# Kernel optimization log

Hardware: AMD Instinct MI355X
Metric: run time of the kernel (lower is better)

Reference implementation:

```python
import math
import jax
import jax.numpy as jnp
from jax import lax

D_MODEL = 1024
BATCH = 4
SEQ = 8192
DEPTH = 4

GRID_W = 64
CTX_LEN = 256
N_MIXERS = 3
N_GDN_LAYERS = (DEPTH + 2) // 3
N_LRU_LAYERS = (DEPTH + 1) // 3
N_HG_LAYERS = DEPTH // 3
EPS = 1e-6
CONV_W = 4
CONV_PAD = (2, 1)
FFN_HIDDEN = -(-(8 * D_MODEL) // (3 * 256)) * 256

GDN_HEADS = 8
GDN_DK = 128
GDN_DV = 128
GDN_CHUNK = 64
GDN_QKV = GDN_HEADS * (2 * GDN_DK + GDN_DV)
GDN_Z = GDN_HEADS * GDN_DV
GDN_IN = GDN_QKV + GDN_Z + 4 * GDN_HEADS

LRU_WIDTH = D_MODEL
LRU_BLOCKS = 8
LRU_BW = LRU_WIDTH // LRU_BLOCKS
LRU_C = 8.0

HG_HEADS = 8
HG_DK = 128
HG_DV = D_MODEL // HG_HEADS
HG_CHUNK = 64
HG_QK = HG_HEADS * HG_DK
HG_V = HG_HEADS * HG_DV
HG_IN = 3 * HG_QK + 2 * HG_V


def rmsnorm(x, w):
    xf = x.astype(jnp.float32)
    y = xf * lax.rsqrt(jnp.mean(xf * xf, axis=-1, keepdims=True) + EPS)
    return (y * w.astype(jnp.float32)).astype(x.dtype)


def l2norm(x):
    xf = x.astype(jnp.float32)
    return xf * lax.rsqrt(jnp.sum(xf * xf, axis=-1, keepdims=True) + EPS)


def modulate(h, shift, scale):
    return h * (1.0 + scale) + shift


def short_conv(x, w, b=None):
    L = x.shape[1]
    xp = jnp.pad(x, ((0, 0), CONV_PAD, (0, 0)))
    y = xp[:, 0:L] * w[0]
    for j in range(1, CONV_W):
        y = y + xp[:, j:j + L] * w[j]
    return y if b is None else y + b


def to_heads(t, n_heads):
    bsz, L, _ = t.shape
    return t.reshape(bsz, L, n_heads, -1).transpose(0, 2, 1, 3)


def flip(t, rev, axis):
    return jnp.flip(t, axis=axis) if rev else t


def to_scan_order(h, col):
    if not col:
        return h
    bsz, L, d = h.shape
    rows = L // GRID_W
    return h.reshape(bsz, rows, GRID_W, d).transpose(0, 2, 1, 3).reshape(bsz, L, d)


def from_scan_order(h, col):
    if not col:
        return h
    bsz, L, d = h.shape
    rows = L // GRID_W
    return h.reshape(bsz, GRID_W, rows, d).transpose(0, 2, 1, 3).reshape(bsz, L, d)


def gated_head_norm(o, z, w):
    bsz, nh, L, dv = o.shape
    y = rmsnorm(o.transpose(0, 2, 1, 3), w) * jax.nn.silu(z.reshape(bsz, L, nh, dv).astype(jnp.float32))
    return y.reshape(bsz, L, nh * dv).astype(z.dtype)


def swiglu(h, w1, w3, w2):
    return (jax.nn.silu(h @ w1) * (h @ w3)) @ w2


def gated_delta_rule(q, k, v, g, beta, s0):
    bsz, nh, L, dk = q.shape
    dv = v.shape[-1]
    C = GDN_CHUNK
    n = L // C
    q, k = (t.astype(jnp.float32).reshape(bsz, nh, n, C, dk) for t in (q, k))
    v = v.astype(jnp.float32).reshape(bsz, nh, n, C, dv)
    g, beta = (t.astype(jnp.float32).reshape(bsz, nh, n, C) for t in (g, beta))
    gcum = jnp.cumsum(g, axis=-1)
    incl = jnp.tril(jnp.ones((C, C), dtype=bool))
    strict = jnp.tril(jnp.ones((C, C), dtype=bool), -1)
    decay = jnp.exp(jnp.where(incl, gcum[..., :, None] - gcum[..., None, :], -jnp.inf))
    kb = k * beta[..., None]
    lmat = jnp.where(strict, jnp.einsum('bhnid,bhnjd->bhnij', kb, k) * decay, 0.0)
    eye = jnp.eye(C, dtype=jnp.float32)
    t_inv = lax.linalg.triangular_solve(eye + lmat, jnp.broadcast_to(eye, lmat.shape),
                                        left_side=True, lower=True, unit_diagonal=True)
    u = t_inv @ (v * beta[..., None])
    w = t_inv @ (kb * jnp.exp(gcum)[..., None])
    a_qk = jnp.einsum('bhnid,bhnjd->bhnij', q, k) * decay
    glast = gcum[..., -1]
    q_dec = q * jnp.exp(gcum)[..., None]
    k_dec = k * jnp.exp(glast[..., None] - gcum)[..., None]
    xs = tuple(jnp.moveaxis(t, 2, 0) for t in (q_dec, k_dec, u, w, a_qk, jnp.exp(glast)))

    def step(s, inp):
        qd, kd, uc, wc, aqk, dl = inp
        v_new = uc - wc @ s
        o = qd @ s + aqk @ v_new
        s = s * dl[..., None, None] + jnp.swapaxes(kd, -1, -2) @ v_new
        return s, o

    s_fin, o = lax.scan(step, s0, xs)
    return jnp.moveaxis(o, 0, 2).reshape(bsz, nh, L, dv), s_fin


def gdn_project(h, w_in, conv_w, a_log, dt_bias):
    bsz, L, _ = h.shape
    p = h @ w_in
    qkv = jax.nn.silu(short_conv(p[..., :GDN_QKV], conv_w))
    z = p[..., GDN_QKV:GDN_QKV + GDN_Z]
    ab = p[..., GDN_QKV + GDN_Z:].astype(jnp.float32).reshape(bsz, L, 2, 2, GDN_HEADS)
    hk = GDN_HEADS * GDN_DK
    q = l2norm(to_heads(qkv[..., :hk], GDN_HEADS)) * (GDN_DK ** -0.5)
    k = l2norm(to_heads(qkv[..., hk:2 * hk], GDN_HEADS))
    v = to_heads(qkv[..., 2 * hk:], GDN_HEADS).astype(jnp.float32)
    g = -jnp.exp(a_log.astype(jnp.float32)) * jax.nn.softplus(ab[:, :, 0] + dt_bias.astype(jnp.float32))
    beta = jax.nn.sigmoid(ab[:, :, 1])
    return q, k, v, g.transpose(2, 0, 3, 1), beta.transpose(2, 0, 3, 1), z


def gdn_mixer(hc, hl, w_in, conv_w, a_log, dt_bias, norm_w, w_out, need_ctx):
    qc, kc, vc, gam_c, bet_c, zc = gdn_project(hc, w_in, conv_w, a_log, dt_bias)
    ql, kl, vl, gam_l, bet_l, zl = gdn_project(hl, w_in, conv_w, a_log, dt_bias)
    s0 = jnp.zeros((hc.shape[0], GDN_HEADS, GDN_DK, GDN_DV), jnp.float32)
    o_c, o_l = [], []
    for d in range(2):
        rev = d == 1
        oc, s_ctx = gated_delta_rule(*[flip(t, rev, 2) for t in (qc, kc, vc, gam_c[d], bet_c[d])], s0)
        ol, _ = gated_delta_rule(*[flip(t, rev, 2) for t in (ql, kl, vl, gam_l[d], bet_l[d])], s_ctx)
        o_c.append(flip(oc, rev, 2))
        o_l.append(flip(ol, rev, 2))
    out_l = gated_head_norm(o_l[0] + o_l[1], zl, norm_w) @ w_out
    out_c = gated_head_norm(o_c[0] + o_c[1], zc, norm_w) @ w_out if need_ctx else None
    return out_c, out_l


def linear_scan(log_a, b, h0):
    def combine(e1, e2):
        la1, b1 = e1
        la2, b2 = e2
        return la1 + la2, jnp.exp(la2) * b1 + b2
    la_cum, h = lax.associative_scan(combine, (log_a, b), axis=1)
    h = h + jnp.exp(la_cum) * h0[:, None, :]
    return h, h[:, -1]


def lru_gates(xr, w_r, b_r, w_i, b_i, lam):
    bsz, L, _ = xr.shape
    xf = xr.astype(jnp.float32)
    xb = xf.reshape(bsz, L, LRU_BLOCKS, LRU_BW)
    r = jax.nn.sigmoid(jnp.einsum('blgi,gij->blgj', xb, w_r.astype(jnp.float32)).reshape(bsz, L, LRU_WIDTH) + b_r)
    ig = jax.nn.sigmoid(jnp.einsum('blgi,gij->blgj', xb, w_i.astype(jnp.float32)).reshape(bsz, L, LRU_WIDTH) + b_i)
    log_a = -LRU_C * r * jax.nn.softplus(-lam.astype(jnp.float32))
    b = jnp.sqrt(-jnp.expm1(2.0 * log_a)) * (ig * xf)
    return log_a, b


def rglru_mixer(hc, hl, w_in, conv_w, conv_b, w_r, b_r, w_i, b_i, lam, w_out, need_ctx):
    def branches(h):
        p = h @ w_in
        return jax.nn.gelu(p[..., :LRU_WIDTH]), short_conv(p[..., LRU_WIDTH:], conv_w, conv_b)
    gate_c, xc = branches(hc)
    gate_l, xl = branches(hl)
    h0 = jnp.zeros((hc.shape[0], LRU_WIDTH), jnp.float32)
    h_c, h_l = [], []
    for d in range(2):
        rev = d == 1
        la, b = lru_gates(xc, w_r[d], b_r[d], w_i[d], b_i[d], lam[d])
        yc, s_ctx = linear_scan(flip(la, rev, 1), flip(b, rev, 1), h0)
        la, b = lru_gates(xl, w_r[d], b_r[d], w_i[d], b_i[d], lam[d])
        yl, _ = linear_scan(flip(la, rev, 1), flip(b, rev, 1), s_ctx)
        h_c.append(flip(yc, rev, 1))
        h_l.append(flip(yl, rev, 1))
    out_l = (gate_l * (h_l[0] + h_l[1]).astype(hl.dtype)) @ w_out
    out_c = (gate_c * (h_c[0] + h_c[1]).astype(hc.dtype)) @ w_out if need_ctx else None
    return out_c, out_l


def gla_chunk(q, k, log_f, v, s0):
    bsz, nh, L, dk = q.shape
    dv = v.shape[-1]
    C = HG_CHUNK
    n = L // C
    q, k, log_f = (t.reshape(bsz, nh, n, C, dk) for t in (q, k, log_f))
    v = v.reshape(bsz, nh, n, C, dv)
    gcum = jnp.cumsum(log_f, axis=-2)
    ref = gcum[..., C // 2:C // 2 + 1, :]
    incl = jnp.tril(jnp.ones((C, C), dtype=bool))
    scores = jnp.einsum('bhnid,bhnjd->bhnij', q * jnp.exp(gcum - ref), k * jnp.exp(ref - gcum))
    o_intra = jnp.where(incl, scores, 0.0) @ v
    glast = gcum[..., -1, :]
    upd = jnp.einsum('bhncd,bhnce->bhnde', k * jnp.exp(glast[..., None, :] - gcum), v)

    def step(s, inp):
        dl, u = inp
        return s * dl[..., :, None] + u, s

    s_fin, s_prev = lax.scan(step, s0, (jnp.moveaxis(jnp.exp(glast), 2, 0), jnp.moveaxis(upd, 2, 0)))
    o_inter = jnp.einsum('bhncd,bhnde->bhnce', q * jnp.exp(gcum), jnp.moveaxis(s_prev, 0, 2))
    return (o_intra + o_inter).reshape(bsz, nh, L, dv), s_fin


def hgrn2_project(h, w_in, lb):
    p = h @ w_in
    q = to_heads(jax.nn.silu(p[..., :HG_QK]), HG_HEADS).astype(jnp.float32)
    v = to_heads(p[..., 3 * HG_QK:3 * HG_QK + HG_V], HG_HEADS).astype(jnp.float32)
    z = p[..., 3 * HG_QK + HG_V:]
    keys, logfs = [], []
    for d in range(2):
        f = lb + (1.0 - lb) * jax.nn.sigmoid(p[..., (1 + d) * HG_QK:(2 + d) * HG_QK].astype(jnp.float32))
        keys.append(to_heads(1.0 - f, HG_HEADS))
        logfs.append(to_heads(jnp.log(f), HG_HEADS))
    return q, v, z, keys, logfs


def hgrn2_mixer(hc, hl, w_in, lb, norm_w, w_out, need_ctx):
    qc, vc, zc, kc, fc = hgrn2_project(hc, w_in, lb)
    ql, vl, zl, kl, fl = hgrn2_project(hl, w_in, lb)
    s0 = jnp.zeros((hc.shape[0], HG_HEADS, HG_DK, HG_DV), jnp.float32)
    o_c, o_l = [], []
    for d in range(2):
        rev = d == 1
        oc, s_ctx = gla_chunk(*[flip(t, rev, 2) for t in (qc, kc[d], fc[d], vc)], s0)
        ol, _ = gla_chunk(*[flip(t, rev, 2) for t in (ql, kl[d], fl[d], vl)], s_ctx)
        o_c.append(flip(oc, rev, 2))
        o_l.append(flip(ol, rev, 2))
    out_l = gated_head_norm(o_l[0] + o_l[1], zl, norm_w) @ w_out
    out_c = gated_head_norm(o_c[0] + o_c[1], zc, norm_w) @ w_out if need_ctx else None
    return out_c, out_l


def setup_inputs(seed: int = 0) -> dict:
    key = jax.random.key(seed)
    keys = iter(jax.random.split(key, 48))
    f32 = jnp.float32

    def normal(shape, scale=1.0):
        return scale * jax.random.normal(next(keys), shape, f32)

    def dense(shape, fan_in, scale=1.0):
        return normal(shape, scale * fan_in ** -0.5)

    def gain(shape):
# ... rest of the reference not shown
```

## Files before the change

kernel.hip:

```cpp
#include <hip/hip_runtime.h>
#include <hip/hip_cooperative_groups.h>
#include <cstdio>
#include <cstdint>
namespace cg = cooperative_groups;

#define DI __device__ __forceinline__
typedef __attribute__((ext_vector_type(8))) short bf16x8;
typedef __attribute__((ext_vector_type(16))) float f32x16;
typedef unsigned short bfr;
typedef __attribute__((ext_vector_type(4))) float f32x4_t;
#define MFMA32(a, b, c) __builtin_amdgcn_mfma_f32_32x32x16_bf16((a), (b), (c), 0, 0, 0)

#ifndef MULTI_LAUNCH
#define MULTI_LAUNCH 0
#endif

constexpr int DM = 1024;
constexpr int NB = 4;
constexpr int SEQ = 8192;
constexpr int CTX = 256;
constexpr int LTOK = CTX + SEQ;
constexpr int T = NB * LTOK;
constexpr int NCH = LTOK / 64;
constexpr int FFH = 2816;
// ... 1184 lines not shown
        }                                                                                                   \
      }
#define PREFETCH(n_)                                                                                        \
    {                                                                                                       \
      const int cs_ = ndir_of((n_), d);                                                                     \
      const size_t rb_ = (size_t)b * LTOK + cs_ * 64;                                                       \
      const size_t tb_ = ((rb_ >> 6) * 8 + h) * 8192;                                                       \
      PF1(0, n_) PF1(1, n_)                                                                                         \
      if (GDN) {                                                                                            \
        const bfr* rec_ = a.m + ((size_t)seq * NCH + (n_)) * 8192;                                          \
        pm0 = *(const uint4*)(rec_ + tid * 8); pm1 = *(const uint4*)(rec_ + 4096 + tid * 8);               \
        const float* g_ = a.gc + (size_t)seq * LTOK + (n_) * 64;                                            \
        pgl = g_[63];                                                                                       \
        const int jb_ = d ? 56 - p8 : p8;                                                                   \
        pg0 = *(const float4*)(g_ + jb_); pg1 = *(const float4*)(g_ + jb_ + 4);                             \
      } else {                                                                                              \
        pm1 = *(const uint4*)(a.m + ((size_t)seq * NCH + (n_)) * 4096 + tid * 8);                           \
        if (tid < 128) pdl = a.dlb[((size_t)seq * NCH + (n_)) * 128 + tid];                                 \
      }                                                                                                     \
    }
    PREFETCH(0);
    for (int n = 0; n < NCH; ++n) {
      const int cs = ndir_of(n, d);
      const size_t rowbase = (size_t)b * LTOK + cs * 64;
      float dl_scalar = 1.f;
      {
        int jjx = jj0; asm volatile("" : "+v"(jjx));
#define FILLA(i) {           const int jj = jjx + 32 * i; const int j = d ? 63 - jj : jj; \
          if (GDN) { \
            const float eg = __expf(pgc##i); const float qs = eg, kbs = -pbt##i * eg, vs = pbt##i; \
            unsigned uq[4] = {pq##i.x, pq##i.y, pq##i.z, pq##i.w}; \
            unsigned uk[4] = {pk##i.x, pk##i.y, pk##i.z, pk##i.w}; \
            unsigned uv[4] = {pv##i.x, pv##i.y, pv##i.z, pv##i.w}; \
            unsigned oq[4], ok[4], ov[4]; \
_Pragma("unroll") \
            for (int e = 0; e < 4; ++e) { \
              oq[e] = pack2(lo2f(uq[e]) * qs, hi2f(uq[e]) * qs); \
              ok[e] = pack2(lo2f(uk[e]) * kbs, hi2f(uk[e]) * kbs); \
              ov[e] = pack2(lo2f(uv[e]) * vs, hi2f(uv[e]) * vs); \
            } \
            *(uint4*)(sQd + j * 136 + c8) = make_uint4(oq[0], oq[1], oq[2], oq[3]); \
            *(uint4*)(sKb + j * 136 + c8) = make_uint4(ok[0], ok[1], ok[2], ok[3]); \
            *(uint4*)(sVn + j * 136 + c8) = make_uint4(ov[0], ov[1], ov[2], ov[3]); \
          } else { \
            *(uint4*)(sQd + j * 136 + c8) = pq##i; \
          } \
         }
        FILLA(0) FILLA(1)
#undef FILLA
        int dkx = dk0; asm volatile("" : "+v"(dkx));
        const int pj = d ? 56 - p8 : p8;
        float ks8[8];
        if (GDN) {
          float g8[8] = {pg0.x, pg0.y, pg0.z, pg0.w, pg1.x, pg1.y, pg1.z, pg1.w};
#pragma unroll
          for (int e = 0; e < 8; ++e) ks8[e] = __expf(pgl - g8[e]);
        }
#define FILLB(i) {           uint4 kv = d ? rev8(pkt##i) : pkt##i; \
          if (GDN) { \
            unsigned uk[4] = {kv.x, kv.y, kv.z, kv.w}; \
            kv = make_uint4(pack2(lo2f(uk[0]) * ks8[0], hi2f(uk[0]) * ks8[1]), pack2(lo2f(uk[1]) * ks8[2], hi2f(uk[1]) * ks8[3]), \
                            pack2(lo2f(uk[2]) * ks8[4], hi2f(uk[2]) * ks8[5]), pack2(lo2f(uk[3]) * ks8[6], hi2f(uk[3]) * ks8[7])); \
          } \
          *(uint4*)(sKd + (dkx + 64 * i) * 72 + pj) = kv; \
          if (!GDN) *(uint4*)(sVn + (dkx + 64 * i) * 72 + pj) = d ? rev8(pv##i) : pv##i; \
         }
        FILLB(0) FILLB(1)
#undef FILLB
        if (GDN) *(uint4*)(sT + (tid >> 3) * 72 + (tid & 7) * 8) = pm0;
        *(uint4*)(sA + (tid >> 3) * 72 + (tid & 7) * 8) = pm1;
        if (GDN) dl_scalar = __expf(pgl);
        else if (tid < 128) sdl[tid] = pdl;
      }
      if (n + 1 < NCH) PREFETCH(n + 1);
      LDS_BARRIER();
      const int mt1 = w >> 2, nt1 = w & 3;
      if (GDN) {
        f32x16 acc, acc2;
#pragma unroll
        for (int e = 0; e < 16; ++e) { acc[e] = 0.f; acc2[e] = 0.f; }
#pragma unroll
        for (int ks = 0; ks < 8; ks += 2) {
          bf16x8 af = *(const bf16x8*)(sKb + (mt1 * 32 + l31) * 136 + ks * 16 + hh * 8);
          bf16x8 bg = *(const bf16x8*)(sS + (nt1 * 32 + l31) * 136 + ks * 16 + hh * 8);
          bf16x8 af2 = *(const bf16x8*)(sKb + (mt1 * 32 + l31) * 136 + (ks + 1) * 16 + hh * 8);
          bf16x8 bg2 = *(const bf16x8*)(sS + (nt1 * 32 + l31) * 136 + (ks + 1) * 16 + hh * 8);
          acc = MFMA32(af, bg, acc);
          acc2 = MFMA32(af2, bg2, acc2);
        }
#pragma unroll
        for (int e = 0; e < 16; ++e) acc[e] += acc2[e];
#pragma unroll
        for (int g = 0; g < 4; ++g) {
          const int pos = mt1 * 32 + 8 * g + 4 * hh;
          const bfr* vp_ = sVn + pos * 136 + nt1 * 32 + l31;
          uint2 o;
          o.x = pack2(bf2f(vp_[0]) + acc[4 * g], bf2f(vp_[136]) + acc[4 * g + 1]);
          o.y = pack2(bf2f(vp_[272]) + acc[4 * g + 2], bf2f(vp_[408]) + acc[4 * g + 3]);
          *(uint2*)(sR + (nt1 * 32 + l31) * 72 + pos) = o;
        }
        LDS_BARRIER();
#pragma unroll
        for (int e = 0; e < 16; ++e) { acc[e] = 0.f; acc2[e] = 0.f; }
#pragma unroll
        for (int ks = 0; ks < 4; ks += 2) {
          bf16x8 af = *(const bf16x8*)(sT + (mt1 * 32 + l31) * 72 + ks * 16 + hh * 8);
          bf16x8 bg = *(const bf16x8*)(sR + (nt1 * 32 + l31) * 72 + ks * 16 + hh * 8);
          bf16x8 af2 = *(const bf16x8*)(sT + (mt1 * 32 + l31) * 72 + (ks + 1) * 16 + hh * 8);
          bf16x8 bg2 = *(const bf16x8*)(sR + (nt1 * 32 + l31) * 72 + (ks + 1) * 16 + hh * 8);
          acc = MFMA32(af, bg, acc);
          acc2 = MFMA32(af2, bg2, acc2);
        }
#pragma unroll
        for (int e = 0; e < 16; ++e) acc[e] += acc2[e];
#pragma unroll
        for (int g = 0; g < 4; ++g) {
          uint2 o; o.x = pack2(acc[4 * g], acc[4 * g + 1]); o.y = pack2(acc[4 * g + 2], acc[4 * g + 3]);
          *(uint2*)(sVn + (nt1 * 32 + l31) * 72 + mt1 * 32 + 8 * g + 4 * hh) = o;
        }
        LDS_BARRIER();
      }
      {
        f32x16 acc, acc2, acc3;
#pragma unroll
        for (int e = 0; e < 16; ++e) { acc[e] = 0.f; acc2[e] = 0.f; acc3[e] = 0.f; }
#pragma unroll
        for (int ks = 0; ks < 4; ++ks) {
          bf16x8 af = *(const bf16x8*)(sQd + (mt1 * 32 + l31) * 136 + ks * 16 + hh * 8);
          bf16x8 bg = *(const bf16x8*)(sS + (nt1 * 32 + l31) * 136 + ks * 16 + hh * 8);
          bf16x8 af2 = *(const bf16x8*)(sQd + (mt1 * 32 + l31) * 136 + (ks + 4) * 16 + hh * 8);
          bf16x8 bg2 = *(const bf16x8*)(sS + (nt1 * 32 + l31) * 136 + (ks + 4) * 16 + hh * 8);
          bf16x8 af3 = *(const bf16x8*)(sA + (mt1 * 32 + l31) * 72 + ks * 16 + hh * 8);
          bf16x8 bg3 = *(const bf16x8*)(sVn + (nt1 * 32 + l31) * 72 + ks * 16 + hh * 8);
          acc = MFMA32(af, bg, acc);
          acc2 = MFMA32(af2, bg2, acc2);
          acc3 = MFMA32(af3, bg3, acc3);
        }
#pragma unroll
        for (int e = 0; e < 16; ++e) acc[e] += acc2[e] + acc3[e];
#pragma unroll
        for (int reg = 0; reg < 16; ++reg) sR[(mt1 * 32 + crow(reg, hh)) * 136 + nt1 * 32 + l31] = f2bf(acc[reg]);
      }
      {
        const int mt = w >> 1;
#pragma unroll
        for (int t = 0; t < 2; ++t)
#pragma unroll
          for (int reg = 0; reg < 16; ++reg) {
            float dl = GDN ? dl_scalar : sdl[mt * 32 + crow(reg, hh)];
            accS[t][reg] *= dl;
          }
#pragma unroll
        for (int ks = 0; ks < 4; ++ks) {
          bf16x8 af = *(const bf16x8*)(sKd + (mt * 32 + l31) * 72 + ks * 16 + hh * 8);
          bf16x8 bg0 = *(const bf16x8*)(sVn + ((2 * (w & 1)) * 32 + l31) * 72 + ks * 16 + hh * 8);
          bf16x8 bg1 = *(const bf16x8*)(sVn + ((2 * (w & 1) + 1) * 32 + l31) * 72 + ks * 16 + hh * 8);
          accS[0] = MFMA32(af, bg0, accS[0]);
          accS[1] = MFMA32(af, bg1, accS[1]);
        }
        LDS_BARRIER();
#pragma unroll
        for (int t = 0; t < 2; ++t) {
          const int nt = 2 * (w & 1) + t;
#pragma unroll
          for (int g = 0; g < 4; ++g) {
            uint2 o; o.x = pack2(accS[t][4 * g], accS[t][4 * g + 1]); o.y = pack2(accS[t][4 * g + 2], accS[t][4 * g + 3]);
            *(uint2*)(sS + (nt * 32 + l31) * 136 + mt * 32 + 8 * g + 4 * hh) = o;
          }
        }
        {
          int tx = tid; asm volatile("" : "+v"(tx));
#pragma unroll
          for (int i = 0; i < 2; ++i) {
            const int j = (tx >> 4) + 32 * i, c8o = (tx & 15) * 8;
            const uint4 ov = *(const uint4*)(sR + j * 136 + c8o);
            if (GDN) *(uint4*)((bfr*)a.m + ((size_t)seq * NCH + n) * 8192 + j * 128 + c8o) = ov;
            else { const int jj = d ? 63 - j : j; *(uint4*)(op + (rowbase + jj) * old + c8o) = ov; }
          }
        }
        if (GDN) asm volatile("" : "+v"(pgl), "+v"(pgc0), "+v"(pgc1), "+v"(pbt0), "+v"(pbt1), "+v"(pg0.x), "+v"(pg0.y), "+v"(pg0.z), "+v"(pg0.w), "+v"(pg1.x), "+v"(pg1.y), "+v"(pg1.z), "+v"(pg1.w));
        else asm volatile("" : "+v"(pdl));
      }
    }
#undef PREFETCH
#undef PF1
    LDS_BARRIER();
  }
}

template <bool REC>
DI void phase_headnorm(const bfr* of, const bfr* ob, const bfr* z, const float* nw, bfr* Y) {
  const int lane = tid_() & 63, w = tid_() >> 6;
  const int c = lane * 16;
  float wv[16];
#pragma unroll
  for (int e = 0; e < 16; ++e) wv[e] = nw[(c + e) & 127];
  const int stride = gridDim.x * 8;
  for (int r0 = bid_() * 8 + w; r0 < T; r0 += 2 * stride) {
    uint4 f0[2], f1[2], b0[2], b1[2], z0[2], z1[2];
#pragma unroll
    for (int k = 0; k < 2; ++k) {
      const int r = r0 + k * stride < T ? r0 + k * stride : r0;
      const bfr *pf, *pb;
      if (REC) {
        const int b = r / LTOK, q = r - b * LTOK, cs = q >> 6, jj = q & 63, h = lane >> 3;
        pf = of + (((size_t)(b * 8 + h)) * NCH + cs) * 8192 + jj * 128 + (c & 127);
        pb = of + (((size_t)((4 + b) * 8 + h)) * NCH + ndir_of(cs, 1)) * 8192 + (63 - jj) * 128 + (c & 127);
      } else {
        pf = of + (size_t)r * 1024 + c; pb = ob + (size_t)r * 1024 + c;
      }
      f0[k] = *(const uint4*)pf; f1[k] = *(const uint4*)(pf + 8);
      b0[k] = *(const uint4*)pb; b1[k] = *(const uint4*)(pb + 8);
      z0[k] = *(const uint4*)(z + (size_t)r * 1024 + c); z1[k] = *(const uint4*)(z + (size_t)r * 1024 + c + 8);
    }
#pragma unroll
    for (int k = 0; k < 2; ++k) {
      const int r = r0 + k * stride;
      unsigned fu[8] = {f0[k].x, f0[k].y, f0[k].z, f0[k].w, f1[k].x, f1[k].y, f1[k].z, f1[k].w};
      unsigned bu[8] = {b0[k].x, b0[k].y, b0[k].z, b0[k].w, b1[k].x, b1[k].y, b1[k].z, b1[k].w};
      unsigned zu[8] = {z0[k].x, z0[k].y, z0[k].z, z0[k].w, z1[k].x, z1[k].y, z1[k].z, z1[k].w};
      float o[16]; float ss = 0;
#pragma unroll
      for (int e = 0; e < 8; ++e) {
        o[2 * e] = lo2f(fu[e]) + lo2f(bu[e]); o[2 * e + 1] = hi2f(fu[e]) + hi2f(bu[e]);
        ss += o[2 * e] * o[2 * e] + o[2 * e + 1] * o[2 * e + 1];
      }
      ss += __shfl_xor(ss, 1); ss += __shfl_xor(ss, 2); ss += __shfl_xor(ss, 4);
      float rstd = rsqrtf(ss * (1.f / 128.f) + 1e-6f);
      unsigned ou[8];
#pragma unroll
      for (int e = 0; e < 8; ++e) {
        float y0 = o[2 * e] * rstd * wv[2 * e] * siluf_(lo2f(zu[e]));
        float y1 = o[2 * e + 1] * rstd * wv[2 * e + 1] * siluf_(hi2f(zu[e]));
        ou[e] = pack2(y0, y1);
      }
      if (r < T) {
        *(uint4*)(Y + (size_t)r * 1024 + c) = make_uint4(ou[0], ou[1], ou[2], ou[3]);
        *(uint4*)(Y + (size_t)r * 1024 + c + 8) = make_uint4(ou[4], ou[5], ou[6], ou[7]);
      }
    }
  }
}

DI int lru_row(int b, int d, int u) { int q = (u < CTX) ? (d ? CTX - 1 - u : u) : (d ? (LTOK - 1 + CTX) - u : u); return b * LTOK + q; }

DI void phase_lru_scan(const bfr* LA, bfr* BV, char* lds) {
  float* sSeg = (float*)lds;
  const int lane = tid_() & 63, w = tid_() >> 6;
  const int seg = w * 2 + (lane >> 5), cl = lane & 31;
  constexpr int SEGL = LTOK / 16;
  constexpr int BS = 16;
  for (int item = bid_(); item < NB * 2 * 32; item += gridDim.x) {
    const int cg_ = item & 31, d = (item >> 5) & 1, b = item >> 6;
    const int ch = cg_ * 32 + cl;
    const size_t base = (size_t)d * T * 1024 + ch;
    float h = 0.f, sl = 0.f;
    for (int u0 = seg * SEGL; u0 < (seg + 1) * SEGL; u0 += BS) {
      const long o0 = (long)base + (long)lru_row(b, d, u0) * 1024;
      const long st = d ? -1024 : 1024;
      bfr la[BS], bv[BS];
#pragma unroll
      for (int e = 0; e < BS; ++e) { la[e] = LA[o0 + e * st]; bv[e] = BV[o0 + e * st]; }
#pragma unroll
      for (int e = 0; e < BS; ++e) { float l = bf2f(la[e]); h = __expf(l) * h + bf2f(bv[e]); sl += l; }
    }
    sSeg[(seg * 2) * 32 + cl] = sl; sSeg[(seg * 2 + 1) * 32 + cl] = h;
    LDS_BARRIER();
    float h0 = 0.f;
    for (int s_ = 0; s_ < seg; ++s_) h0 = __expf(sSeg[(s_ * 2) * 32 + cl]) * h0 + sSeg[(s_ * 2 + 1) * 32 + cl];
    h = h0;
    for (int u0 = seg * SEGL; u0 < (seg + 1) * SEGL; u0 += BS) {
      const long o0 = (long)base + (long)lru_row(b, d, u0) * 1024;
      const long st = d ? -1024 : 1024;
      bfr la[BS], bv[BS];
#pragma unroll
      for (int e = 0; e < BS; ++e) { la[e] = LA[o0 + e * st]; bv[e] = BV[o0 + e * st]; }
#pragma unroll
      for (int e = 0; e < BS; ++e) { h = __expf(bf2f(la[e])) * h + bf2f(bv[e]); bv[e] = f2bf(h); }
#pragma unroll
      for (int e = 0; e < BS; ++e) BV[o0 + e * st] = bv[e];
    }
    LDS_BARRIER();
  }
}

DI void phase_lru_combine(const bfr* P, const bfr* BV, bfr* Y) {
  const size_t total = (size_t)T * 128;
  for (size_t i = (size_t)bid_() * NTHR + tid_(); i < total; i += (size_t)gridDim.x * NTHR) {
    size_t r = i >> 7; int c = (int)(i & 127) * 8;
    uint4 g = *(const uint4*)(P + r * 2048 + c);
    uint4 f = *(const uint4*)(BV + r * 1024 + c);
    uint4 bk = *(const uint4*)(BV + ((size_t)T + r) * 1024 + c);
    unsigned gu[4] = {g.x, g.y, g.z, g.w}, fu[4] = {f.x, f.y, f.z, f.w}, bu[4] = {bk.x, bk.y, bk.z, bk.w}, ou[4];
#pragma unroll
    for (int e = 0; e < 4; ++e) {
      float y0 = geluf_(lo2f(gu[e])) * (lo2f(fu[e]) + lo2f(bu[e]));
      float y1 = geluf_(hi2f(gu[e])) * (hi2f(fu[e]) + hi2f(bu[e]));
      ou[e] = pack2(y0, y1);
    }
    *(uint4*)(Y + r * 1024 + c) = make_uint4(ou[0], ou[1], ou[2], ou[3]);
  }
}

template <int D_>
DI void hg_column(uint4* fr, const float lb, const bfr* sQs, bfr* sQe, bfr* sKe, bfr* qdst, int qdld, int c, float& dl_out) {
  float lf[64];
  float gc = 0.f, ref = 0.f;
#pragma unroll
  for (int j = 0; j < 64; ++j) {
    const int jj = D_ ? 63 - j : j;
    const unsigned u = ((const unsigned*)fr)[jj >> 1];
    const float raw = (jj & 1) ? hi2f(u) : lo2f(u);
    const float f = lb + (1.f - lb) * sigmoidf_(raw);
    lf[j] = __logf(f);
    gc += lf[j];
    if (j == 32) ref = gc;
  }
  const float glast = gc;
  gc = 0.f;
  unsigned short kd[64];
#pragma unroll
  for (int j = 0; j < 64; ++j) {
    const int jj = D_ ? 63 - j : j;
    gc += lf[j];
    const float kf = 1.f - __expf(lf[j]);
    const float qs = bf2f(sQs[jj * 128 + c]);
    sQe[(D_ * 64 + j) * 136 + c] = f2bf(qs * __expf(gc - ref));
    sKe[(D_ * 64 + j) * 136 + c] = f2bf(kf * __expf(ref - gc));
    kd[jj] = f2bf(kf * __expf(glast - gc));
    qdst[(size_t)jj * qdld] = f2bf(qs * __expf(gc));
  }
#pragma unroll
  for (int i = 0; i < 8; ++i)
    fr[i] = make_uint4(kd[8 * i] | ((unsigned)kd[8 * i + 1] << 16), kd[8 * i + 2] | ((unsigned)kd[8 * i + 3] << 16),
                       kd[8 * i + 4] | ((unsigned)kd[8 * i + 5] << 16), kd[8 * i + 6] | ((unsigned)kd[8 * i + 7] << 16));
  dl_out = __expf(glast);
}

DI void phase_hg_intra(const Params& p, int layer, char* lds) {
  bfr* sQe = (bfr*)lds;
  bfr* sKe = sQe + 2 * 64 * 136;
  bfr* sQs = sKe + 2 * 64 * 136;
  bfr* Q = (bfr*)(p.ws + UB);
  bfr* QD1 = (bfr*)p.ws;
  bfr* SC = (bfr*)(p.ws + 6 * UB);
  float* DLB = (float*)(p.ws + OFF_AB);
  const int tid = tid_(), lane = tid & 63, w = tid >> 6, l31 = lane & 31, hh = lane >> 5;
  for (int item = bid_(); item < NB * 8 * NCH; item += gridDim.x) {
    const int cs = item % NCH, bh = item / NCH, h = bh & 7, b = bh >> 3;
    const size_t rowbase = (size_t)b * LTOK + cs * 64;
#pragma unroll
    for (int i = 0; i < 2; ++i) {
      int cc = tid + 512 * i; int row = cc >> 4, c8 = (cc & 15) * 8;
      uint4 u = *(const uint4*)(Q + (rowbase + row) * 1024 + h * 128 + c8);
      unsigned uu[4] = {u.x, u.y, u.z, u.w}, oo[4];
#pragma unroll
      for (int e = 0; e < 4; ++e) oo[e] = pack2(siluf_(lo2f(uu[e])), siluf_(hi2f(uu[e])));
      *(uint4*)(sQs + row * 128 + c8) = make_uint4(oo[0], oo[1], oo[2], oo[3]);
    }
    LDS_BARRIER();
    if (tid < 256) {
      const int d = tid >> 7, c = tid & 127, hc = h * 128 + c;
      float x0 = p.hg_lb_logits[hc], x1 = p.hg_lb_logits[1024 + hc], x2 = p.hg_lb_logits[2048 + hc], x3 = p.hg_lb_logits[3072 + hc];
      float mx = fmaxf(fmaxf(x0, x1), fmaxf(x2, x3));
      float e0 = expf(x0 - mx), e1 = expf(x1 - mx), e2 = expf(x2 - mx), e3 = expf(x3 - mx);
      float inv = 1.f / (e0 + e1 + e2 + e3);
      float lb = 0.f;
      if (layer >= 1) lb += e1 * inv;
      if (layer >= 2) lb += e2 * inv;
      if (layer >= 3) lb += e3 * inv;
      bfr* fcol = (bfr*)(p.ws + (size_t)(2 + d) * UB) + (((rowbase >> 6) * 8 + h) * 8192) + c * 64;
      uint4 fr[8];
#pragma unroll
      for (int i = 0; i < 8; ++i) fr[i] = *(const uint4*)(fcol + 8 * i);
      float dl;
      if (d == 0) hg_column<0>(fr, lb, sQs, sQe, sKe, Q + rowbase * 1024 + hc, 1024, c, dl);
      else hg_column<1>(fr, lb, sQs, sQe, sKe, QD1 + rowbase * 1024 + hc, 1024, c, dl);
#pragma unroll
      for (int i = 0; i < 8; ++i) *(uint4*)(fcol + 8 * i) = fr[i];
      const int seq = (d * 4 + b) * 8 + h;
      DLB[((size_t)seq * NCH + ndir_of(cs, d)) * 128 + c] = dl;
    }
    LDS_BARRIER();
    {
      const int d = w >> 2, mt = (w >> 1) & 1, nt = w & 1;
      f32x16 acc;
#pragma unroll
      for (int e = 0; e < 16; ++e) acc[e] = 0.f;
#pragma unroll
      for (int ks = 0; ks < 8; ++ks) {
        bf16x8 af = *(const bf16x8*)(sQe + (d * 64 + mt * 32 + l31) * 136 + ks * 16 + hh * 8);
        bf16x8 bg = *(const bf16x8*)(sKe + (d * 64 + nt * 32 + l31) * 136 + ks * 16 + hh * 8);
        acc = MFMA32(af, bg, acc);
      }
      const int seq = (d * 4 + b) * 8 + h;
      bfr* dst = SC + ((size_t)seq * NCH + ndir_of(cs, d)) * 4096;
#pragma unroll
      for (int reg = 0; reg < 16; ++reg) {
        int i_ = mt * 32 + crow(reg, hh), j_ = nt * 32 + l31;
        dst[i_ * 64 + j_] = (j_ <= i_) ? f2bf(acc[reg]) : (bfr)0;
      }
    }
    LDS_BARRIER();
  }
}

DI void phase_final(const Params& p) {
  const int lane = tid_() & 63, w = tid_() >> 6;
  const int stride = gridDim.x * 8;
  float4 wv[4];
#pragma unroll
  for (int i = 0; i < 4; ++i) wv[i] = *(const float4*)(p.norm_final + lane * 4 + 256 * i);
  for (int r0 = bid_() * 8 + w; r0 < NB * SEQ; r0 += 4 * stride) {
    float4 v[4][4];
#pragma unroll
    for (int k = 0; k < 4; ++k)
#pragma unroll
      for (int i = 0; i < 4; ++i) v[k][i] = *(const float4*)(p.out + (size_t)(r0 + k * stride) * DM + lane * 4 + 256 * i);
#pragma unroll
    for (int k = 0; k < 4; ++k) {
      float ss = 0;
#pragma unroll
      for (int i = 0; i < 4; ++i) ss += v[k][i].x * v[k][i].x + v[k][i].y * v[k][i].y + v[k][i].z * v[k][i].z + v[k][i].w * v[k][i].w;
#pragma unroll
      for (int o = 32; o > 0; o >>= 1) ss += __shfl_xor(ss, o);
      const float rstd = rsqrtf(ss * (1.f / 1024.f) + 1e-6f);
#pragma unroll
      for (int i = 0; i < 4; ++i) {
        float4 o; o.x = v[k][i].x * rstd * wv[i].x; o.y = v[k][i].y * rstd * wv[i].y; o.z = v[k][i].z * rstd * wv[i].z; o.w = v[k][i].w * rstd * wv[i].w;
        *(float4*)(p.out + (size_t)(r0 + k * stride) * DM + lane * 4 + 256 * i) = o;
      }
    }
  }
}

#define XB_TMO      128
#define XB_XCNT(j)  (256  + 64 * (j))
#define XB_XSUB(j)  (1280 + 64 * (j))
#define XB_XGEN(j)  (2304 + 64 * (j))
#define XB_TOP      3328
#define XB_TOPGEN   3392
#define XCD_BAR_WORDS 3456
#define XB_SPIN_CAP (1u << 18)
#define LAS __attribute__((address_space(3)))

__device__ __forceinline__ unsigned xb_ld(unsigned* p)              { return __hip_atomic_load(p, __ATOMIC_RELAXED, __HIP_MEMORY_SCOPE_AGENT); }
__device__ __forceinline__ unsigned xb_add(unsigned* p, unsigned v) { return __hip_atomic_fetch_add(p, v, __ATOMIC_RELAXED, __HIP_MEMORY_SCOPE_AGENT); }
__device__ __forceinline__ unsigned xb_xcc_id() { return (unsigned)__builtin_amdgcn_s_getreg((3 << 11) | 20) & 0xFu; }
#define XB_SPIN(cond, bar) do { unsigned _sp = 0; while (cond) { __builtin_amdgcn_s_sleep(1); \
    if ((++_sp & 255u) == 0u) { if (xb_ld(&(bar)[XB_TMO])) break; if (_sp > XB_SPIN_CAP) { atomicAdd(&(bar)[XB_TMO], 1u); break; } } } } while (0)

struct XcdBarrier {
    unsigned* bar; unsigned x;
    volatile LAS unsigned* st;
};

__device__ __forceinline__ XcdBarrier xcd_barrier_post(unsigned* bar, volatile LAS unsigned* st) {
    XcdBarrier b; b.bar = bar; b.x = xb_xcc_id(); b.st = st;
    if (threadIdx.x == 0) (void)xb_add(&bar[XB_XCNT(b.x)], 1u);
    return b;
}
__device__ __forceinline__ void xcd_barrier_complete(unsigned* bar, unsigned x, unsigned& nloc, unsigned& nx) {
    const unsigned G = gridDim.x * gridDim.y * gridDim.z;
    unsigned sum, cnt, mine, sp = 0u;
    for (;;) {
        sum = 0u; cnt = 0u; mine = 0u;
#pragma unroll
        for (unsigned j = 0; j < 16; ++j) { const unsigned c = xb_ld(&bar[XB_XCNT(j)]); sum += c; cnt += (c > 0u) ? 1u : 0u; mine = (j == x) ? c : mine; }
        if (sum == G) break;
        __builtin_amdgcn_s_sleep(1);
        if ((++sp & 255u) == 0u) { if (xb_ld(&bar[XB_TMO])) break; if (sp > XB_SPIN_CAP) { atomicAdd(&bar[XB_TMO], 1u); break; } }
    }
    nloc = mine > 0u ? mine : 1u; nx = cnt > 0u ? cnt : 1u;
}

__device__ __forceinline__ void xcd_barrier(const XcdBarrier& b) {
    asm volatile("s_waitcnt vmcnt(0)" ::: "memory");
    __syncthreads();
    if (threadIdx.x == 0) {
        unsigned* bar = b.bar;
        __builtin_amdgcn_s_waitcnt(0);
        unsigned nloc = b.st[0], nx = b.st[1];
        const unsigned old = xb_add(&bar[XB_XSUB(b.x)], 1u);
        const unsigned gen = old / nloc;
        if (old + 1u == (gen + 1u) * nloc) {
            __builtin_amdgcn_fence(__ATOMIC_RELEASE, "agent");
            asm volatile("s_waitcnt vmcnt(0)" ::: "memory");
            const unsigned og = xb_add(&bar[XB_TOP], 1u);
            const unsigned tg = og / nx;
            if (og + 1u == (tg + 1u) * nx) xb_add(&bar[XB_TOPGEN], 1u);
            else XB_SPIN(xb_ld(&bar[XB_TOPGEN]) == tg, bar);
            __builtin_amdgcn_fence(__ATOMIC_ACQUIRE, "agent");
            xb_add(&bar[XB_XGEN(b.x)], 1u);
            asm volatile("s_waitcnt vmcnt(0)" ::: "memory");
        } else {
            XB_SPIN(xb_ld(&bar[XB_XGEN(b.x)]) == gen, bar);
            __builtin_amdgcn_fence(__ATOMIC_ACQUIRE, "agent");
            asm volatile("s_waitcnt vmcnt(0)" ::: "memory");
        }
    }
    __syncthreads();
}


__global__ void __launch_bounds__(NTHR) fwd_megakernel(Params p) {
  extern __shared__ __attribute__((aligned(16))) char lds[];
  cg::grid_group grid = cg::this_grid();
  volatile LAS unsigned* xst = (volatile LAS unsigned*)(lds + 147456 + 256);
  if (threadIdx.x == 0) { xst[0] = 0u; xst[1] = 0u; xst[2] = 0u; xst[3] = 0u; }
  __syncthreads();
  (void)xcd_barrier_post((unsigned*)(p.ws + OFF_BAR), xst);
  int ph = 0;
  const int lo = p.ph_lo, hi = p.ph_hi;
#define PHASE(...) { if (ph >= lo && ph < hi) { __VA_ARGS__; if (ph + 1 < hi) { XcdBarrier xb_; xb_.bar = (unsigned*)(p.ws + OFF_BAR); xb_.x = xb_xcc_id(); xb_.st = (volatile LAS unsigned*)(lds + 147456 + 256); xcd_barrier(xb_); } } ++ph; }
  const float* MODB = (const float*)(p.ws + OFF_MOD);
  bfr* H = (bfr*)p.ws;
  const bfr* WB = (const bfr*)(p.ws + OFF_WB);
  { phase_mod(p, lds); phase_wprep(p, 0, lds, 5, (int)bid_() - 128, (int)gridDim.x - 128); grid.sync(); if (threadIdx.x == 0) { unsigned nl_, nx_; xcd_barrier_complete((unsigned*)(p.ws + OFF_BAR), xb_xcc_id(), nl_, nx_); xst[0] = nl_; xst[1] = nx_; } __syncthreads(); ++ph; }
#pragma unroll 1
  for (int layer = 0; layer < 4; ++layer) {
    const bool colmaj = (layer & 1) != 0;
    const bool first = layer == 0;
    const bool last = layer == 3;
    const int kind = layer % 3, jl = layer / 3;
    const float* MODL = MODB + (size_t)layer * 5 * 6144;
    PHASE({ phase_norm(p, layer, p.norm_mix + layer * 1024, 0, 1, colmaj, first); phase_wprep(p, layer, lds, first ? 2 : 2, bid_(), gridDim.x); });
    if (kind == 0) {
      PHASE({ EpiGdnIn e{WB + WB_IN, (bfr*)(p.ws + 3 * UB), (bfr*)(p.ws + 6 * UB), (float*)(p.ws + OFF_AB)};
              gemm_phase_glds16(H, 17, e, lds); });
      PHASE(phase_conv<0>((const bfr*)(p.ws + 3 * UB), 3072, 0, (bfr*)p.ws, 3072, p.gdn_conv + (size_t)jl * 4 * 3072, nullptr));
      PHASE(phase_gdn_intra(p, jl, lds));
      PHASE({ ScanArgs a;
              a.q0 = a.q1 = (const bfr*)p.ws; a.qld0 = a.qld1 = 3072;
              a.k0 = (const bfr*)p.ws + 1024; a.kld = 3072;
              a.kt0 = a.kt1 = (const bfr*)(p.ws + 5 * UB);
              a.v = (const bfr*)p.ws + 2048; a.vld = 3072;
              a.m = (const bfr*)(p.ws + 3 * UB); a.gc = (const float*)(p.ws + OFF_GC); a.bt = (const float*)(p.ws + OFF_BT); a.dlb = nullptr;
              a.o0 = a.o1 = nullptr; a.old0 = a.old1 = 0;
              phase_scan<true>(a, lds); });
      PHASE(phase_headnorm<true>((const bfr*)(p.ws + 3 * UB), nullptr, (const bfr*)(p.ws + 6 * UB), p.gdn_norm + jl * 128, (bfr*)p.ws));
      PHASE({ EpiResid e{WB + WB_OUT, &p, MODL + 2 * 1024, colmaj, first, 1024};
              gemm_phase_glds16((const bfr*)p.ws, 4, e, lds, 1024, 128, last); if (!last) gemm_phase<128>((const bfr*)p.ws, 1024, 1024, 8, e, lds, 256, 8); });
    } else if (kind == 1) {
      PHASE({ EpiPlain e{WB + WB_IN, (bfr*)(p.ws + UB), 2048, 1024};
              gemm_phase_glds16(H, 8, e, lds); });
      PHASE(phase_conv<1>((const bfr*)(p.ws + UB), 2048, 1024, (bfr*)p.ws, 1024, p.lru_conv_w + (size_t)jl * 4 * 1024, p.lru_conv_b + jl * 1024));
      PHASE({ EpiLruGate e{WB + WB_GATE, p.lru_b_r + jl * 2048, p.lru_b_i + jl * 2048,
                           p.lru_lambda + jl * 2048, (const bfr*)p.ws, (bfr*)(p.ws + 3 * UB), (bfr*)(p.ws + 5 * UB)};
              gemm_phase<256>((const bfr*)p.ws, 1024, 128, 32, e, lds); });
      PHASE(phase_lru_scan((const bfr*)(p.ws + 3 * UB), (bfr*)(p.ws + 5 * UB), lds));
      PHASE(phase_lru_combine((const bfr*)(p.ws + UB), (const bfr*)(p.ws + 5 * UB), (bfr*)p.ws));
      PHASE({ EpiResid e{WB + WB_OUT, &p, MODL + 2 * 1024, colmaj, first, 1024};
              gemm_phase_glds16((const bfr*)p.ws, 4, e, lds, 1024, 128, last); if (!last) gemm_phase<128>((const bfr*)p.ws, 1024, 1024, 8, e, lds, 256, 8); });
    } else {
      PHASE({ EpiHgIn e{WB + WB_IN, p.ws};
              gemm_phase_glds16(H, 20, e, lds); });
      PHASE(phase_hg_intra(p, layer, lds));
      PHASE({ ScanArgs a;
              a.q0 = (const bfr*)(p.ws + UB); a.q1 = (const bfr*)p.ws; a.qld0 = a.qld1 = 1024;
              a.k0 = nullptr; a.kld = 0;
              a.kt0 = (const bfr*)(p.ws + 2 * UB); a.kt1 = (const bfr*)(p.ws + 3 * UB);
              a.v = (const bfr*)(p.ws + 4 * UB); a.vld = 0;
              a.m = (const bfr*)(p.ws + 6 * UB); a.gc = nullptr; a.bt = nullptr; a.dlb = (const float*)(p.ws + OFF_AB);
              a.o0 = (bfr*)(p.ws + UB); a.o1 = (bfr*)p.ws; a.old0 = a.old1 = 1024;
              phase_scan<false>(a, lds); });
      PHASE(phase_headnorm<false>((const bfr*)(p.ws + UB), (const bfr*)p.ws, (const bfr*)(p.ws + 5 * UB), p.hg_norm + jl * 128, (bfr*)(p.ws + 6 * UB)));
      PHASE({ EpiResid e{WB + WB_OUT, &p, MODL + 2 * 1024, colmaj, first, 1024};
              gemm_phase_glds16((const bfr*)(p.ws + 6 * UB), 4, e, lds, 1024, 128, last); if (!last) gemm_phase<128>((const bfr*)(p.ws + 6 * UB), 1024, 1024, 8, e, lds, 256, 8); });
    }
    PHASE(phase_norm(p, layer, p.norm_ffn + layer * 1024, 3, 4, false, false));
    PHASE({ EpiFfnUp e{WB + WB_W1, (bfr*)(p.ws + UB)};
            gemm_phase_glds16(H, 22, e, lds, 1024, last ? 128 : 132, last); });
    PHASE({ EpiResid e{WB + WB_W2, &p, MODL + 5 * 1024, false, false, FFH};
            gemm_phase_glds16((const bfr*)(p.ws + UB), 4, e, lds, FFH, 128, last); if (!last) gemm_phase<128>((const bfr*)(p.ws + UB), FFH, FFH, 8, e, lds, 256, 8);
            if (!last) { const int b7 = bid_() & 7; phase_wprep(p, layer + 1, lds, 5, b7 >= 2 ? (bid_() >> 3) * 6 + (b7 - 2) : -1, (gridDim.x >> 3) * 6); } });
  }
  PHASE(phase_final(p));
#undef PHASE
}

constexpr int N_PHASES = 1 + 10 + 10 + 9 + 10 + 1;

extern "C" void kernel_launch(void* const* d_in, const int* in_sizes, int n_in, void* d_out, int out_size, void* d_ws,
                              size_t ws_size, hipStream_t stream) {
  static int grid_blocks = 0;
  if (!grid_blocks) {
    if (ws_size < WS_NEED) { fprintf(stderr, "kernel_launch: workspace too small: %zu < %zu\n", ws_size, (size_t)WS_NEED); grid_blocks = -1; return; }
    int dev = 0, cus = 0, per_cu = 0;
    hipGetDevice(&dev);
    hipDeviceGetAttribute(&cus, hipDeviceAttributeMultiprocessorCount, dev);
    if (hipFuncSetAttribute((const void*)fwd_megakernel, hipFuncAttributeMaxDynamicSharedMemorySize, LDS_BYTES) != hipSuccess) {
      fprintf(stderr, "kernel_launch: hipFuncSetAttribute failed\n"); grid_blocks = -1; return;
    }
    hipOccupancyMaxActiveBlocksPerMultiprocessor(&per_cu, (const void*)fwd_megakernel, NTHR, LDS_BYTES);
    if (per_cu < 1) { fprintf(stderr, "kernel_launch: occupancy query gave %d\n", per_cu); per_cu = 1; }
    if (per_cu > 1) per_cu = 1;
    grid_blocks = cus * per_cu;
    (void)hipGetLastError();
  }
  if (grid_blocks < 0) return;
  Params p{};
  const float** fp = (const float**)&p;
  for (int i = 0; i < 31; ++i) fp[i] = (const float*)d_in[i];
  p.out = (float*)d_out;
  p.ws = (char*)d_ws;
  hipMemsetAsync((char*)d_ws + OFF_BAR, 0, BAR_BYTES, stream);
#if MULTI_LAUNCH
  for (int ph = 0; ph < N_PHASES; ++ph) {
    p.ph_lo = ph; p.ph_hi = ph + 1;
    hipLaunchKernelGGL(fwd_megakernel, dim3(grid_blocks), dim3(NTHR), LDS_BYTES, stream, p);
  }
#else
  p.ph_lo = 0; p.ph_hi = N_PHASES;
  void* args[] = {&p};
  hipError_t e = hipLaunchCooperativeKernel((const void*)fwd_megakernel, dim3(grid_blocks), dim3(NTHR), args, LDS_BYTES, stream);
  if (e != hipSuccess) fprintf(stderr, "cooperative launch failed: %s (grid %d)\n", hipGetErrorString(e), grid_blocks);
#endif
}
```

Measured before the change: 8.361 ms.

## Split HGRN2 column gate prep across all threads and move weight prep into norm phase

The per-column gate cumulative-sum work in the HGRN2 intra-chunk phase used to run on 256 threads, each handling 64 timesteps. It is now split into two halves of 32 timesteps across all 512 threads, with partial sums exchanged through LDS and a barrier. This halves the serial exp/log chain per thread. The initial weight-prep work for layer 0 is also moved out of the mod phase and into the first norm phase, which removes it from the startup stretch before the first grid sync.

```diff
diff --git a/kernel.hip b/kernel.hip
--- a/kernel.hip
+++ b/kernel.hip
@@ -1510,36 +1510,38 @@
   }
 }
 
-template <int D_>
-DI void hg_column(uint4* fr, const float lb, const bfr* sQs, bfr* sQe, bfr* sKe, bfr* qdst, int qdld, int c, float& dl_out) {
-  float lf[64];
-  float gc = 0.f, ref = 0.f;
-#pragma unroll
-  for (int j = 0; j < 64; ++j) {
-    const int jj = D_ ? 63 - j : j;
-    const unsigned u = ((const unsigned*)fr)[jj >> 1];
-    const float raw = (jj & 1) ? hi2f(u) : lo2f(u);
+template <int D_, int H_>
+DI void hg_column(uint4* fr, const float lb, const bfr* sQs, bfr* sQe, bfr* sKe, bfr* qdst, int qdld, int c, float* sx, float& dl_out) {
+  float lf[32];
+  float sum = 0.f;
+#pragma unroll
+  for (int jl = 0; jl < 32; ++jl) {
+    const int q = D_ ? 31 - jl : jl;
+    const unsigned u = ((const unsigned*)fr)[q >> 1];
+    const float raw = (q & 1) ? hi2f(u) : lo2f(u);
     const float f = lb + (1.f - lb) * sigmoidf_(raw);
-    lf[j] = __logf(f);
-    gc += lf[j];
-    if (j == 32) ref = gc;
-  }
-  const float glast = gc;
-  gc = 0.f;
-  unsigned short kd[64];
-#pragma unroll
-  for (int j = 0; j < 64; ++j) {
-    const int jj = D_ ? 63 - j : j;
-    gc += lf[j];
-    const float kf = 1.f - __expf(lf[j]);
+    lf[jl] = __logf(f);
+    sum += lf[jl];
+  }
+  sx[H_ * 2] = sum; sx[H_ * 2 + 1] = lf[0];
+  LDS_BARRIER();
+  const float sum0 = sx[0], sum1 = sx[2], lf32 = sx[3];
+  const float glast = sum0 + sum1, ref = sum0 + lf32;
+  float gc = H_ ? sum0 : 0.f;
+  unsigned short kd[32];
+#pragma unroll
+  for (int jl = 0; jl < 32; ++jl) {
+    const int j = 32 * H_ + jl, jj = D_ ? 63 - j : j, q = D_ ? 31 - jl : jl;
+    gc += lf[jl];
+    const float kf = 1.f - __expf(lf[jl]);
     const float qs = bf2f(sQs[jj * 128 + c]);
     sQe[(D_ * 64 + j) * 136 + c] = f2bf(qs * __expf(gc - ref));
     sKe[(D_ * 64 + j) * 136 + c] = f2bf(kf * __expf(ref - gc));
-    kd[jj] = f2bf(kf * __expf(glast - gc));
+    kd[q] = f2bf(kf * __expf(glast - gc));
     qdst[(size_t)jj * qdld] = f2bf(qs * __expf(gc));
   }
 #pragma unroll
-  for (int i = 0; i < 8; ++i)
+  for (int i = 0; i < 4; ++i)
     fr[i] = make_uint4(kd[8 * i] | ((unsigned)kd[8 * i + 1] << 16), kd[8 * i + 2] | ((unsigned)kd[8 * i + 3] << 16),
                        kd[8 * i + 4] | ((unsigned)kd[8 * i + 5] << 16), kd[8 * i + 6] | ((unsigned)kd[8 * i + 7] << 16));
   dl_out = __expf(glast);
@@ -1549,6 +1551,7 @@
   bfr* sQe = (bfr*)lds;
   bfr* sKe = sQe + 2 * 64 * 136;
   bfr* sQs = sKe + 2 * 64 * 136;
+  float* sXc = (float*)(sQs + 64 * 128);
   bfr* Q = (bfr*)(p.ws + UB);
   bfr* QD1 = (bfr*)p.ws;
   bfr* SC = (bfr*)(p.ws + 6 * UB);
@@ -1567,8 +1570,8 @@
       *(uint4*)(sQs + row * 128 + c8) = make_uint4(oo[0], oo[1], oo[2], oo[3]);
     }
     LDS_BARRIER();
-    if (tid < 256) {
-      const int d = tid >> 7, c = tid & 127, hc = h * 128 + c;
+    {
+      const int d = (tid >> 7) & 1, c = tid & 127, hf = tid >> 8, hc = h * 128 + c;
       float x0 = p.hg_lb_logits[hc], x1 = p.hg_lb_logits[1024 + hc], x2 = p.hg_lb_logits[2048 + hc], x3 = p.hg_lb_logits[3072 + hc];
       float mx = fmaxf(fmaxf(x0, x1), fmaxf(x2, x3));
       float e0 = expf(x0 - mx), e1 = expf(x1 - mx), e2 = expf(x2 - mx), e3 = expf(x3 - mx);
@@ -1577,17 +1580,22 @@
       if (layer >= 1) lb += e1 * inv;
       if (layer >= 2) lb += e2 * inv;
       if (layer >= 3) lb += e3 * inv;
-      bfr* fcol = (bfr*)(p.ws + (size_t)(2 + d) * UB) + (((rowbase >> 6) * 8 + h) * 8192) + c * 64;
-      uint4 fr[8];
-#pragma unroll
-      for (int i = 0; i < 8; ++i) fr[i] = *(const uint4*)(fcol + 8 * i);
+      const int sh = d ? 1 - hf : hf;
+      bfr* fcol = (bfr*)(p.ws + (size_t)(2 + d) * UB) + (((rowbase >> 6) * 8 + h) * 8192) + c * 64 + 32 * sh;
+      uint4 fr[4];
+#pragma unroll
+      for (int i = 0; i < 4; ++i) fr[i] = *(const uint4*)(fcol + 8 * i);
+      float* sx = sXc + (d * 128 + c) * 4;
       float dl;
-      if (d == 0) hg_column<0>(fr, lb, sQs, sQe, sKe, Q + rowbase * 1024 + hc, 1024, c, dl);
-      else hg_column<1>(fr, lb, sQs, sQe, sKe, QD1 + rowbase * 1024 + hc, 1024, c, dl);
-#pragma unroll
-      for (int i = 0; i < 8; ++i) *(uint4*)(fcol + 8 * i) = fr[i];
-      const int seq = (d * 4 + b) * 8 + h;
-      DLB[((size_t)seq * NCH + ndir_of(cs, d)) * 128 + c] = dl;
+      bfr* q0 = Q + rowbase * 1024 + hc; bfr* q1 = QD1 + rowbase * 1024 + hc;
+      if (d == 0) { if (hf == 0) hg_column<0, 0>(fr, lb, sQs, sQe, sKe, q0, 1024, c, sx, dl); else hg_column<0, 1>(fr, lb, sQs, sQe, sKe, q0, 1024, c, sx, dl); }
+      else { if (hf == 0) hg_column<1, 0>(fr, lb, sQs, sQe, sKe, q1, 1024, c, sx, dl); else hg_column<1, 1>(fr, lb, sQs, sQe, sKe, q1, 1024, c, sx, dl); }
+#pragma unroll
+      for (int i = 0; i < 4; ++i) *(uint4*)(fcol + 8 * i) = fr[i];
+      if (hf == 0) {
+        const int seq = (d * 4 + b) * 8 + h;
+        DLB[((size_t)seq * NCH + ndir_of(cs, d)) * 128 + c] = dl;
+      }
     }
     LDS_BARRIER();
     {
@@ -1724,7 +1732,7 @@
   const float* MODB = (const float*)(p.ws + OFF_MOD);
   bfr* H = (bfr*)p.ws;
   const bfr* WB = (const bfr*)(p.ws + OFF_WB);
-  { phase_mod(p, lds); phase_wprep(p, 0, lds, 5, (int)bid_() - 128, (int)gridDim.x - 128); grid.sync(); if (threadIdx.x == 0) { unsigned nl_, nx_; xcd_barrier_complete((unsigned*)(p.ws + OFF_BAR), xb_xcc_id(), nl_, nx_); xst[0] = nl_; xst[1] = nx_; } __syncthreads(); ++ph; }
+  { phase_mod(p, lds); grid.sync(); if (threadIdx.x == 0) { unsigned nl_, nx_; xcd_barrier_complete((unsigned*)(p.ws + OFF_BAR), xb_xcc_id(), nl_, nx_); xst[0] = nl_; xst[1] = nx_; } __syncthreads(); ++ph; }
 #pragma unroll 1
   for (int layer = 0; layer < 4; ++layer) {
     const bool colmaj = (layer & 1) != 0;
@@ -1732,7 +1740,7 @@
     const bool last = layer == 3;
     const int kind = layer % 3, jl = layer / 3;
     const float* MODL = MODB + (size_t)layer * 5 * 6144;
-    PHASE({ phase_norm(p, layer, p.norm_mix + layer * 1024, 0, 1, colmaj, first); phase_wprep(p, layer, lds, first ? 2 : 2, bid_(), gridDim.x); });
+    PHASE({ phase_norm(p, layer, p.norm_mix + layer * 1024, 0, 1, colmaj, first); phase_wprep(p, layer, lds, first ? 7 : 2, bid_(), gridDim.x); });
     if (kind == 0) {
       PHASE({ EpiGdnIn e{WB + WB_IN, (bfr*)(p.ws + 3 * UB), (bfr*)(p.ws + 6 * UB), (float*)(p.ws + OFF_AB)};
               gemm_phase_glds16(H, 17, e, lds); });
```

New measurement: 8.280 ms. Within noise of the previous version (-1.0%).
